# Kernel optimization log

Hardware: AMD Instinct MI355X
Metric: run time of the kernel (lower is better)

Reference implementation:

```python
"""Hybrid bidirectional encoder trunk (Hymba-style parallel head groups).

Each layer:
  h = RMSNorm(x)
  one combined input projection h @ w_in whose columns are split among
    group A: differential attention (4 heads, QK-norm, ALiBi |t-s| penalty)
    group B: bidirectional HGRN2 gated linear recurrence (4 heads, state 128x128,
             one chunkwise scan per direction with separate forget gates / lower bounds)
  x = x + concat(A_out, B_out) @ w_out
  x = x + SwiGLU-MLP with a centred width-3 depthwise convolution between the
          up-projection and the activation

Inputs : x_prompt (BATCH, SEQ, D_MODEL), x_sample (DEC_BATCH, DEC_SEQ, D_MODEL), weights.
Outputs: (y_prompt (BATCH, SEQ, D_MODEL), y_sample (DEC_BATCH, DEC_SEQ, D_MODEL)).
"""
import math
import jax, jax.numpy as jnp
from jax import lax
import numpy as np

D_MODEL = 1024
BATCH = 2
SEQ = 8192
DEPTH = 1
DEC_BATCH = 8
DEC_SEQ = 8192

MIX_WIDTH = D_MODEL
ATTN_WIDTH = MIX_WIDTH // 2
REC_WIDTH = MIX_WIDTH - ATTN_WIDTH
ATTN_HEADS = 4
ATTN_VDIM = ATTN_WIDTH // ATTN_HEADS
ATTN_QKDIM = ATTN_VDIM // 2
REC_HEADS = 4
REC_VDIM = REC_WIDTH // REC_HEADS
D_FF = ((8 * D_MODEL // 3 + 127) // 128) * 128
CONV_WIDTH = 3
Q_BLOCK = 128
CHUNK = 64
NORM_EPS = 1e-6
IN_WIDTH = 3 * ATTN_WIDTH + 5 * REC_WIDTH


def rms_norm(x, w, eps=NORM_EPS):
    x32 = x.astype(jnp.float32)
    y = x32 * lax.rsqrt(jnp.mean(x32 * x32, axis=-1, keepdims=True) + eps)
    return (y * w.astype(jnp.float32)).astype(x.dtype)


def alibi_slopes(n_heads):
    start = 2.0 ** (-8.0 / n_heads)
    return jnp.asarray(np.array([start ** (i + 1) for i in range(n_heads)], dtype=np.float32))


def diff_attention(q, k, v, lam, slopes):
    """q, k: (B,H,2,L,dk) f32; v: (B,H,L,dv) f32; returns (B,L,H,dv).
    Two softmax maps per head (same ALiBi bias), weights = p1 - lam * p2."""
    B, H, _, L, dk = q.shape
    nb = L // Q_BLOCK
    qb = q.reshape(B, H, 2, nb, Q_BLOCK, dk).transpose(3, 0, 1, 2, 4, 5)
    qpos = jnp.arange(L, dtype=jnp.int32).reshape(nb, Q_BLOCK)
    kpos = jnp.arange(L, dtype=jnp.int32)
    scale = dk ** -0.5

    def block(args):
        qblk, pos = args
        s = jnp.einsum('bhjqd,bhjkd->bhjqk', qblk, k) * scale
        dist = jnp.abs(pos[:, None] - kpos[None, :]).astype(jnp.float32)
        s = s - slopes[None, :, None, None, None] * dist[None, None, None]
        p = jax.nn.softmax(s, axis=-1)
        a = p[:, :, 0] - lam * p[:, :, 1]
        return jnp.einsum('bhqk,bhkv->bhqv', a, v)

    o = lax.map(block, (qb, qpos))
    return o.transpose(1, 0, 3, 2, 4).reshape(B, L, H, -1)


def gla_chunk_scan(q, k, v, logf):
    """Chunkwise gated linear recurrence with per-key-dim decay.
    S_t = diag(f_t) S_{t-1} + k_t v_t^T,  o_t = S_t^T q_t.
    q, k, logf: (B,H,L,K); v: (B,H,L,V); all f32. Returns (B,H,L,V)."""
    B, H, L, K = q.shape
    V = v.shape[-1]
    n = L // CHUNK

    def to_chunks(t):
        return t.reshape(B, H, n, CHUNK, t.shape[-1]).transpose(2, 0, 1, 3, 4)

    mask = jnp.tril(jnp.ones((CHUNK, CHUNK), dtype=bool))

    def step(S, xs):
        qc, kc, vc, lfc = xs
        G = jnp.cumsum(lfc, axis=-2)
        o_inter = jnp.einsum('bhtk,bhkv->bhtv', qc * jnp.exp(G), S)
        diff = G[:, :, :, None, :] - G[:, :, None, :, :]
        decay = jnp.exp(jnp.where(mask[:, :, None], diff, -jnp.inf))
        A = jnp.einsum('bhtk,bhsk,bhtsk->bhts', qc, kc, decay)
        o_intra = jnp.einsum('bhts,bhsv->bhtv', A, vc)
        G_last = G[:, :, -1:, :]
        S_new = (jnp.exp(G_last[:, :, 0, :])[..., None] * S
                 + jnp.einsum('bhsk,bhsv->bhkv', kc * jnp.exp(G_last - G), vc))
        return S_new, o_inter + o_intra

    S0 = jnp.zeros((B, H, K, V), jnp.float32)
    _, o = lax.scan(step, S0, (to_chunks(q), to_chunks(k), to_chunks(v), to_chunks(logf)))
    return o.transpose(1, 2, 0, 3, 4).reshape(B, H, L, V)


def encoder_layer(x, l, norm_mix_w, w_in, q_norm_w, k_norm_w, lambda_q1, lambda_k1,
                  lambda_q2, lambda_k2, attn_out_norm_w, lb_fwd, lb_bwd, rec_out_norm_w,
                  w_out, norm_ffn_w, w_up, conv_w, conv_b, w_down):
    f32 = jnp.float32
    B, L, _ = x.shape
    h = rms_norm(x, norm_mix_w)
    proj = h @ w_in
    sizes = [ATTN_WIDTH] * 3 + [REC_WIDTH] * 5
    idx = np.cumsum(sizes)[:-1].tolist()
    aq, ak, av, rq, rf_f, rf_b, ri, rg = jnp.split(proj, idx, axis=-1)

    aq = rms_norm(aq.reshape(B, L, ATTN_HEADS, 2, ATTN_QKDIM), q_norm_w)
    ak = rms_norm(ak.reshape(B, L, ATTN_HEADS, 2, ATTN_QKDIM), k_norm_w)
    aq = aq.transpose(0, 2, 3, 1, 4).astype(f32)
    ak = ak.transpose(0, 2, 3, 1, 4).astype(f32)
    av = av.reshape(B, L, ATTN_HEADS, ATTN_VDIM).transpose(0, 2, 1, 3).astype(f32)
    lam_init = 0.8 - 0.6 * math.exp(-0.3 * l)
    lam = (jnp.exp(jnp.sum(lambda_q1.astype(f32) * lambda_k1.astype(f32)))
           - jnp.exp(jnp.sum(lambda_q2.astype(f32) * lambda_k2.astype(f32))) + lam_init)
    ao = diff_attention(aq, ak, av, lam, alibi_slopes(ATTN_HEADS))
    ao = rms_norm(ao, attn_out_norm_w) * (1.0 - lam_init)
    ao = ao.reshape(B, L, ATTN_WIDTH).astype(x.dtype)

    def heads(t):
        return t.reshape(B, L, REC_HEADS, -1).transpose(0, 2, 1, 3).astype(f32)

    rq_h = heads(jax.nn.silu(rq))
    ri_h = heads(ri)

    def direction(f_logits, lb_table, reverse):
        lb = jnp.cumsum(jax.nn.softmax(lb_table.astype(f32), axis=0), axis=0)[l]
        f = heads(lb + (1.0 - lb) * jax.nn.sigmoid(f_logits.astype(f32)))
        logf = jnp.log(f)
        kk = 1.0 - f
        qq, vv = rq_h, ri_h
        if reverse:
            qq, kk, vv, logf = (jnp.flip(t, axis=2) for t in (qq, kk, vv, logf))
        o = gla_chunk_scan(qq, kk, vv, logf)
        return jnp.flip(o, axis=2) if reverse else o

    ro = direction(rf_f, lb_fwd, False) + direction(rf_b, lb_bwd, True)
    ro = ro.transpose(0, 2, 1, 3)
    ro = rms_norm(ro, rec_out_norm_w) * jax.nn.silu(
        rg.reshape(B, L, REC_HEADS, REC_VDIM).astype(f32))
    ro = ro.reshape(B, L, REC_WIDTH).astype(x.dtype)

    x = x + jnp.concatenate([ao, ro], axis=-1) @ w_out

    h = rms_norm(x, norm_ffn_w)
    u = h @ w_up
    pad = CONV_WIDTH // 2
    u_pad = jnp.pad(u, ((0, 0), (pad, pad), (0, 0)))
    c = conv_b
    for j in range(CONV_WIDTH):
        c = c + u_pad[:, j:j + L] * conv_w[j]
    gate, up = jnp.split(c, 2, axis=-1)
    x = x + (jax.nn.silu(gate) * up) @ w_down
    return x


def setup_inputs(seed: int = 0) -> dict:
    key = jax.random.key(seed)
    ks = jax.random.split(key, 24)
    f32 = jnp.float32

    def nrm(k, shape, scale):
        return jax.random.normal(k, shape, f32) * scale

    return {
        "x_prompt": nrm(ks[0], (BATCH, SEQ, D_MODEL), 1.0),
        "x_sample": nrm(ks[1], (DEC_BATCH, DEC_SEQ, D_MODEL), 1.0),
        "norm_mix_w": 1.0 + nrm(ks[2], (DEPTH, D_MODEL), 0.02),
        "w_in": nrm(ks[3], (DEPTH, D_MODEL, IN_WIDTH), D_MODEL ** -0.5),
        "q_norm_w": 1.0 + nrm(ks[4], (DEPTH, ATTN_QKDIM), 0.02),
        "k_norm_w": 1.0 + nrm(ks[5], (DEPTH, ATTN_QKDIM), 0.02),
        "lambda_q1": nrm(ks[6], (DEPTH, ATTN_QKDIM), 0.1),
        "lambda_k1": nrm(ks[7], (DEPTH, ATTN_QKDIM), 0.1),
        "lambda_q2": nrm(ks[8], (DEPTH, ATTN_QKDIM), 0.1),
        "lambda_k2": nrm(ks[9], (DEPTH, ATTN_QKDIM), 0.1),
        "attn_out_norm_w": 1.0 + nrm(ks[10], (DEPTH, ATTN_VDIM), 0.02),
        "lb_fwd": nrm(ks[11], (DEPTH + 1, REC_WIDTH), 0.5),
        "lb_bwd": nrm(ks[12], (DEPTH + 1, REC_WIDTH), 0.5),
        "rec_out_norm_w": 1.0 + nrm(ks[13], (DEPTH, REC_VDIM), 0.02),
        "w_out": nrm(ks[14], (DEPTH, MIX_WIDTH, D_MODEL), MIX_WIDTH ** -0.5),
        "norm_ffn_w": 1.0 + nrm(ks[15], (DEPTH, D_MODEL), 0.02),
        "w_up": nrm(ks[16], (DEPTH, D_MODEL, 2 * D_FF), D_MODEL ** -0.5),
        "conv_w": nrm(ks[17], (DEPTH, CONV_WIDTH, 2 * D_FF), CONV_WIDTH ** -0.5),
        "conv_b": nrm(ks[18], (DEPTH, 2 * D_FF), 0.02),
        "w_down": nrm(ks[19], (DEPTH, D_FF, D_MODEL), D_FF ** -0.5),
    }


def run_trunk(x, norm_mix_w, w_in, q_norm_w, k_norm_w, lambda_q1, lambda_k1, lambda_q2,
              lambda_k2, attn_out_norm_w, lb_fwd, lb_bwd, rec_out_norm_w, w_out,
              norm_ffn_w, w_up, conv_w, conv_b, w_down):
    for l in range(DEPTH):
        x = encoder_layer(x, l, norm_mix_w[l], w_in[l], q_norm_w[l], k_norm_w[l],
                          lambda_q1[l], lambda_k1[l], lambda_q2[l], lambda_k2[l],
                          attn_out_norm_w[l], lb_fwd, lb_bwd, rec_out_norm_w[l], w_out[l],
                          norm_ffn_w[l], w_up[l], conv_w[l], conv_b[l], w_down[l])
    return x


def reference(x_prompt, x_sample, norm_mix_w, w_in, q_norm_w, k_norm_w, lambda_q1,
              lambda_k1, lambda_q2, lambda_k2, attn_out_norm_w, lb_fwd, lb_bwd,
              rec_out_norm_w, w_out, norm_ffn_w, w_up, conv_w, conv_b, w_down):
    y_prompt = run_trunk(x_prompt, norm_mix_w, w_in, q_norm_w, k_norm_w, lambda_q1,
                         lambda_k1, lambda_q2, lambda_k2, attn_out_norm_w, lb_fwd, lb_bwd,
                         rec_out_norm_w, w_out, norm_ffn_w, w_up, conv_w, conv_b, w_down)
    y_sample = run_trunk(x_sample, norm_mix_w, w_in, q_norm_w, k_norm_w, lambda_q1,
                         lambda_k1, lambda_q2, lambda_k2, attn_out_norm_w, lb_fwd, lb_bwd,
                         rec_out_norm_w, w_out, norm_ffn_w, w_up, conv_w, conv_b, w_down)
    return (y_prompt, y_sample)
```

## Files before the change

kernel.hip:

```cpp
#include <hip/hip_runtime.h>
#include <hip/hip_cooperative_groups.h>
#include <cstdio>
#include <cstdint>
namespace cg = cooperative_groups;

namespace pg8 {
#define PG8_LAS __attribute__((address_space(3)))
typedef unsigned short bf16_t;
typedef short bf16x8 __attribute__((ext_vector_type(8)));
typedef float f32x4 __attribute__((ext_vector_type(4)));
typedef unsigned u32x4 __attribute__((ext_vector_type(4)));
constexpr int BM = 256, BK = 64, HALF = 128, HTB = HALF * BK * 2  , STAGE_BYTES = 8 * HTB, NXCD = 8, WGM = 8;

__host__ __device__ __forceinline__ int lds_byte(int r, int c) { const int st = (r >> 4) * 2 + (c >> 5), rr = r & 15, cc = c & 31, ob = rr * 64 + cc * 2; return st * 1024 + (ob ^ (((ob >> 9) & 1) << 5)); }
__host__ __device__ __forceinline__ void stage_rc(int b, int& R, int& C) { const int st = b / 1024, sb = b % 1024, swz = sb ^ (((sb >> 9) & 1) << 5); R = (st >> 1) * 16 + swz / 64; C = (st & 1) * 32 + (swz % 64) / 2; }
__host__ __device__ __forceinline__ int perm32(int rho) { const int n = rho >> 4, i = rho & 15; return 8 * (i >> 2) + 4 * n + (i & 3); }

struct Unit { int pm, pn; };
struct Gemm { const bf16_t* A; const bf16_t* Bt; int M, N, K; };

struct StaticOrder {
    int nM, nN, nwg, G, c;
    __host__ __device__ void init(int M, int N, int G_, int c_) { nM = M / BM; nN = N / BM; nwg = nM * nN; G = G_; c = c_; }
    __host__ __device__ bool next(int i, Unit& u) const {
        const long L = (long)i * G + c; if (L >= nwg) return false;
        int wgid = (int)L; { const int q = nwg / NXCD, r = nwg % NXCD, xcd = wgid % NXCD, off = wgid / NXCD; wgid = (xcd < r ? xcd * (q + 1) : r * (q + 1) + (xcd - r) * q) + off; }
        const int nig = WGM * nN, gid = wgid / nig, fm = gid * WGM, gsz = (nM - fm) < WGM ? (nM - fm) : WGM;
        u.pm = fm + ((wgid % nig) % gsz); u.pn = (wgid % nig) / gsz; return true;
    }
    int ovl = 0;
    __device__ __forceinline__ long arow(const Unit& u) const { return ovl ? (long)(u.pm / 33) * 8192 + 254 * (u.pm % 33) - 1 : (long)u.pm * BM; }
    __device__ __forceinline__ void a_ready(const Unit&) const {}
    __device__ __forceinline__ void done(const Unit&) const {}
};

__device__ __forceinline__ unsigned cvt_pk_bf16(float lo, float hi) { unsigned r; asm volatile("v_cvt_pk_bf16_f32 %0, %1, %2" : "=v"(r) : "v"(lo), "v"(hi)); return r; }
typedef float f32x2 __attribute__((ext_vector_type(2)));
template <class Epi, class Sched, bool ALIGN_EPI = false, bool SP2 = false>
__device__ __forceinline__ void gemm_phase(PG8_LAS unsigned char* lds, const Gemm g, const Sched& S, const Epi& E) {
    int tid = threadIdx.x; asm volatile("" : "+v"(tid));
    const int wid = __builtin_amdgcn_readfirstlane(tid >> 6), lane = tid & 63, wr = wid >> 2, wc = wid & 3, fr = lane & 15, fq = lane >> 4;
    const int K = g.K, nt = K / BK;
    unsigned voffA[2], voffB[2];
#pragma unroll
    for (int i = 0; i < 2; ++i) { int R, C; stage_rc(tid * 16 + i * 8192, R, C); const int Rb = Epi::PERM ? ((R & ~31) + perm32(R & 31)) : R;
        const int Ra = S.ovl ? ((R & ~63) + 4 * (R & 15) + ((R >> 4) & 3)) : R;
        voffA[i] = (unsigned)(Ra * K + C) * 2u; voffB[i] = (unsigned)(Rb * K + C) * 2u; }
    const size_t kstep = (size_t)(BK * 2);
    const size_t hstep = (size_t)HALF * K * 2;
    const size_t tstep = 2 * hstep;
    const unsigned ldsw = (unsigned)wid * 1024u;
    const int aoff = lds_byte(wr * 64 + fr, fq * 8), boff = lds_byte(wc * 32 + fr, fq * 8);
#define PG8_SA(b, h) (((b) * 2 + (h)) * HTB)
#define PG8_SB(b, h) ((4 + (b) * 2 + (h)) * HTB)
#define PG8_STAGE(bufoff, gbase, voff) do { _Pragma("unroll") for (int _i = 0; _i < 2; ++_i) \
        __builtin_amdgcn_global_load_lds((const unsigned*)((const char*)(gbase) + (voff)[_i]), (PG8_LAS unsigned*)(lds + (bufoff) + ldsw + _i * 8192), 16, 0, 0); } while (0)
#define PG8_LDA(dst, b, h) do { _Pragma("unroll") for (int m = 0; m < 4; ++m) _Pragma("unroll") for (int k = 0; k < 2; ++k) dst[m][k] = *(const PG8_LAS bf16x8*)(lds + PG8_SA(b, h) + aoff + m * 2048 + k * 1024); } while (0)
#define PG8_LDB(dst, b, h) do { _Pragma("unroll") for (int n = 0; n < 2; ++n) _Pragma("unroll") for (int k = 0; k < 2; ++k) dst[n][k] = *(const PG8_LAS bf16x8*)(lds + PG8_SB(b, h) + boff + n * 2048 + k * 1024); } while (0)
#define PG8_MMA(ai, bj, At, Bt) do { __builtin_amdgcn_s_setprio(1); _Pragma("unroll") for (int m = 0; m < 4; ++m) _Pragma("unroll") for (int n = 0; n < 2; ++n) _Pragma("unroll") for (int k = 0; k < 2; ++k) \
        acc[ai][bj][m][n] = __builtin_amdgcn_mfma_f32_16x16x32_bf16(Bt[n][k], At[m][k], acc[ai][bj][m][n], 0, 0, 0); __builtin_amdgcn_s_setprio(0); } while (0)
#define PG8_WAIT_V(n) asm volatile("s_waitcnt vmcnt(" #n ")" ::: "memory")
#define PG8_WAIT_L(n) asm volatile("s_waitcnt lgkmcnt(" #n ")" ::: "memory")
#define PG8_BAR __builtin_amdgcn_s_barrier()
#define PG8_SCHED __builtin_amdgcn_sched_barrier(0)
    Unit cur, nxt; int ui = 0;
    if (!S.next(0, cur)) return;
    f32x4 acc[2][2][4][2];
#pragma unroll
    for (int a = 0; a < 2; ++a)
#pragma unroll
        for (int b = 0; b < 2; ++b)
#pragma unroll
            for (int m = 0; m < 4; ++m)
#pragma unroll
                for (int n = 0; n < 2; ++n) acc[a][b][m][n] = (f32x4){0.f, 0.f, 0.f, 0.f};
    bf16x8 At[4][2], B0[2][2], B1[2][2];
    const long rowb = (long)K * 2;
    const char* cA = (const char*)g.A + S.arow(cur) * rowb; const char* cB = (const char*)g.Bt + (size_t)cur.pn * tstep;
    S.a_ready(cur);
    if constexpr (SP2) {
        PG8_STAGE(PG8_SB(0, 0), cB, voffB); PG8_STAGE(PG8_SB(0, 1), cB + hstep, voffB); PG8_STAGE(PG8_SA(0, 0), cA, voffA); PG8_STAGE(PG8_SA(0, 1), cA + hstep, voffA);
        if (wr == 1) PG8_BAR;
        PG8_WAIT_V(2); PG8_BAR;
        PG8_STAGE(PG8_SB(1, 0), cB + kstep, voffB); PG8_STAGE(PG8_SA(1, 0), cA + kstep, voffA); PG8_STAGE(PG8_SB(1, 1), cB + hstep + kstep, voffB);
        PG8_WAIT_V(6); PG8_BAR;
    } else {
        PG8_STAGE(PG8_SB(0, 0), cB, voffB); PG8_STAGE(PG8_SA(0, 0), cA, voffA); PG8_STAGE(PG8_SB(0, 1), cB + hstep, voffB); PG8_STAGE(PG8_SA(0, 1), cA + hstep, voffA);
        if (wr == 1) PG8_BAR;
        PG8_WAIT_V(4); PG8_BAR;
        PG8_STAGE(PG8_SB(1, 0), cB + kstep, voffB); PG8_STAGE(PG8_SA(1, 0), cA + kstep, voffA); PG8_STAGE(PG8_SB(1, 1), cB + hstep + kstep, voffB);
        PG8_WAIT_V(6); PG8_BAR;
    }
    for (;;) {
        const bool has_next = S.next(ui + 1, nxt);
        const char* nA = has_next ? (const char*)g.A + S.arow(nxt) * rowb : cA; const char* nB = has_next ? (const char*)g.Bt + (size_t)nxt.pn * tstep : cB;
        for (int t = 0; t < nt; t += 2) {
            const bool last = (t == nt - 2);
            const char* a1 = cA + (size_t)(t + 1) * kstep;
            const char* a2 = last ? nA : cA + (size_t)(t + 2) * kstep; const char* b2 = last ? nB : cB + (size_t)(t + 2) * kstep;
            const char* a3 = a2 + kstep; const char* b3 = b2 + kstep;
            if (last && has_next) S.a_ready(nxt);
            if constexpr (SP2) {
            PG8_LDB(B0, 0, 0); PG8_LDB(B1, 0, 1); PG8_SCHED; PG8_LDA(At, 0, 0); PG8_STAGE(PG8_SA(1, 1), a1 + hstep, voffA);
            PG8_WAIT_V(8); PG8_WAIT_L(0); PG8_BAR; PG8_MMA(0, 0, At, B0); PG8_MMA(0, 1, At, B1); PG8_BAR; PG8_SCHED;
            PG8_LDA(At, 0, 1); PG8_STAGE(PG8_SB(0, 0), b2, voffB); PG8_STAGE(PG8_SB(0, 1), b2 + hstep, voffB); PG8_STAGE(PG8_SA(0, 0), a2, voffA);
            PG8_WAIT_V(8); PG8_WAIT_L(0); PG8_BAR; PG8_MMA(1, 0, At, B0); PG8_MMA(1, 1, At, B1); PG8_BAR; PG8_SCHED;
            PG8_LDB(B0, 1, 0); PG8_LDB(B1, 1, 1); PG8_SCHED; PG8_LDA(At, 1, 0); PG8_STAGE(PG8_SA(0, 1), a2 + hstep, voffA);
            PG8_WAIT_V(8); PG8_WAIT_L(0); PG8_BAR; PG8_MMA(0, 0, At, B0); PG8_MMA(0, 1, At, B1); PG8_BAR; PG8_SCHED;
            PG8_LDA(At, 1, 1); PG8_STAGE(PG8_SB(1, 0), b3, voffB); PG8_STAGE(PG8_SB(1, 1), b3 + hstep, voffB); PG8_STAGE(PG8_SA(1, 0), a3, voffA);
            PG8_WAIT_V(8); PG8_WAIT_L(0); PG8_BAR; PG8_MMA(1, 0, At, B0); PG8_MMA(1, 1, At, B1); PG8_BAR; PG8_SCHED;
            } else {
            PG8_LDB(B0, 0, 0); PG8_SCHED; PG8_LDA(At, 0, 0); PG8_STAGE(PG8_SA(1, 1), a1 + hstep, voffA);
            PG8_WAIT_L(8); PG8_BAR; PG8_WAIT_L(0); PG8_MMA(0, 0, At, B0); PG8_BAR; PG8_SCHED;
            PG8_LDB(B1, 0, 1); PG8_STAGE(PG8_SB(0, 0), b2, voffB);
            PG8_BAR; PG8_WAIT_L(0); PG8_MMA(0, 1, At, B1); PG8_BAR;
            PG8_LDA(At, 0, 1); PG8_STAGE(PG8_SA(0, 0), a2, voffA);
            PG8_BAR; PG8_WAIT_L(0); PG8_MMA(1, 0, At, B0); PG8_BAR; PG8_SCHED;
            PG8_STAGE(PG8_SB(0, 1), b2 + hstep, voffB);
            PG8_WAIT_V(6); PG8_BAR; PG8_MMA(1, 1, At, B1); PG8_BAR;
            PG8_LDB(B0, 1, 0); PG8_SCHED; PG8_LDA(At, 1, 0); PG8_STAGE(PG8_SA(0, 1), a2 + hstep, voffA);
            PG8_WAIT_L(8); PG8_BAR; PG8_WAIT_L(0); PG8_MMA(0, 0, At, B0); PG8_BAR; PG8_SCHED;
            PG8_LDB(B1, 1, 1); PG8_STAGE(PG8_SB(1, 0), b3, voffB);
            PG8_BAR; PG8_WAIT_L(0); PG8_MMA(0, 1, At, B1); PG8_BAR;
            PG8_LDA(At, 1, 1); PG8_STAGE(PG8_SA(1, 0), a3, voffA);
            PG8_BAR; PG8_WAIT_L(0); PG8_MMA(1, 0, At, B0); PG8_BAR; PG8_SCHED;
            PG8_STAGE(PG8_SB(1, 1), b3 + hstep, voffB);
            PG8_WAIT_V(6); PG8_BAR; PG8_MMA(1, 1, At, B1); PG8_BAR;
            }
        }
        if constexpr (ALIGN_EPI) { if (wr == 0) PG8_BAR; }
        if constexpr (!Epi::AFTER_DRAIN) { E(acc, cur, wr, wc, fr, fq); S.done(cur); }
        if (!has_next) break;
#pragma unroll
        for (int a = 0; a < 2; ++a)
#pragma unroll
            for (int b = 0; b < 2; ++b)
#pragma unroll
                for (int m = 0; m < 4; ++m)
#pragma unroll
                    for (int n = 0; n < 2; ++n) acc[a][b][m][n] = (f32x4){0.f, 0.f, 0.f, 0.f};
        cur = nxt; cA = nA; cB = nB; ++ui;
        if constexpr (ALIGN_EPI) { if (wr == 1) PG8_BAR; }
    }
    PG8_WAIT_V(0);
    if constexpr (!ALIGN_EPI) { if (wr == 0) PG8_BAR; }
    PG8_BAR;
    if constexpr (Epi::AFTER_DRAIN) { E.fused(acc, cur, wr, wc, fr, fq, lds, wid, lane); S.done(cur); }
#undef PG8_SA
#undef PG8_SB
#undef PG8_STAGE
#undef PG8_LDA
#undef PG8_LDB
#undef PG8_MMA
#undef PG8_WAIT_V
#undef PG8_WAIT_L
#undef PG8_BAR
#undef PG8_SCHED
}
}

constexpr int DM = 1024, SEQL = 8192, NSEQ = 10, MTOK = NSEQ * SEQL, INW = 4096, DFF = 2816, DFF2 = 5632, NHEAD = 4;
constexpr int MPROMPT = 2 * SEQL;
constexpr float NORM_EPS = 1e-6f;
constexpr float LOG2E = 1.4426950408889634f;
typedef unsigned short bf16_t;
typedef short bf16x8 __attribute__((ext_vector_type(8)));
typedef short s16x4 __attribute__((ext_vector_type(4)));
typedef float f32x4 __attribute__((ext_vector_type(4)));
typedef float f32x16 __attribute__((ext_vector_type(16)));
typedef unsigned u32x4 __attribute__((ext_vector_type(4)));
typedef unsigned u32x2 __attribute__((ext_vector_type(2)));
typedef float f32x2 __attribute__((ext_vector_type(2)));
#define LAS __attribute__((address_space(3)))

constexpr size_t MiB = 1u << 20;
constexpr size_t WS_CTL = 0;
constexpr size_t WS_WIN = 1 * MiB;
constexpr size_t WS_WOUT = 9 * MiB;
constexpr size_t WS_WUP = 11 * MiB;
constexpr size_t WS_WDOWN = 22 * MiB;
constexpr size_t WS_XN = 32 * MiB;
constexpr size_t WS_PROJ = 192 * MiB;
constexpr size_t WS_OF = 832 * MiB;
constexpr size_t WS_OB = 912 * MiB;
constexpr size_t WS_U = 192 * MiB;
constexpr size_t WS_ACT = 192 * MiB;
constexpr size_t WS_END = 992 * MiB;
constexpr int NSLAB = 2, SLABROWS = MTOK / NSLAB;

constexpr int LDS_BYTES = 143360;
constexpr int LDS_MISC = 131072 + 8192;

__device__ __forceinline__ unsigned cvtpk(float lo, float hi) { unsigned r; asm("v_cvt_pk_bf16_f32 %0, %1, %2" : "=v"(r) : "v"(lo), "v"(hi)); return r; }
__device__ __forceinline__ float bf_lo(unsigned u) { return __uint_as_float(u << 16); }
__device__ __forceinline__ float bf_hi(unsigned u) { return __uint_as_float(u & 0xffff0000u); }
__device__ __forceinline__ float ex2(float x) { return __builtin_amdgcn_exp2f(x); }
__device__ __forceinline__ float lg2(float x) { return __builtin_amdgcn_logf(x); }
__device__ __forceinline__ float rcpf(float x) { return __builtin_amdgcn_rcpf(x); }
__device__ __forceinline__ float siluf(float x) { return x * rcpf(1.f + ex2(-x * LOG2E)); }
__device__ __forceinline__ float wave_sum(float v) {
#pragma unroll
    for (int o = 1; o < 64; o <<= 1) v += __shfl_xor(v, o);
    return v;
// ... 120 lines not shown
                const size_t ro = (size_t)(r0 + ai * 128 + m * 16) * DM + col0;
#pragma unroll
                for (int bj = 0; bj < 2; ++bj)
#pragma unroll
                    for (int n = 0; n < 2; ++n) {
                        const f32x4 r = *(const f32x4*)(rb + ro + bj * 128 + 4 * n);
                        const pg8::f32x4 a = acc[ai][bj][m][n];
                        f32x4 o; o[0] = r[0] + a[0]; o[1] = r[1] + a[1]; o[2] = r[2] + a[2]; o[3] = r[3] + a[3];
                        *(f32x4*)(ob + ro + bj * 128 + 4 * n) = o;
                    }
            }
    }
};

struct EpiResidB {
    static constexpr bool PERM = true, AFTER_DRAIN = false;
    const float* xp; const float* xs; bf16_t* X1B;
    __device__ __forceinline__ void operator()(const pg8::f32x4 (&acc)[2][2][4][2], const pg8::Unit& u, int wr, int wc, int fr, int fq) const {
        const int rowt = u.pm * 256;
        const float* rb = xrow_ptr(xp, xs, rowt);
        bf16_t* ob = X1B + (size_t)rowt * DM;
        int r0 = wr * 64 + fr, col0 = u.pn * 256 + wc * 32 + 8 * fq;
        asm volatile("" : "+v"(r0), "+v"(col0));
#pragma unroll
        for (int ai = 0; ai < 2; ++ai)
#pragma unroll
            for (int m = 0; m < 4; ++m) {
                const size_t ro = (size_t)(r0 + ai * 128 + m * 16) * DM + col0;
#pragma unroll
                for (int bj = 0; bj < 2; ++bj) {
                    const f32x4 ra = *(const f32x4*)(rb + ro + bj * 128), rc = *(const f32x4*)(rb + ro + bj * 128 + 4);
                    const pg8::f32x4 a = acc[ai][bj][m][0], c = acc[ai][bj][m][1];
                    u32x4 w; w.x = cvtpk(ra[0] + a[0], ra[1] + a[1]); w.y = cvtpk(ra[2] + a[2], ra[3] + a[3]); w.z = cvtpk(rc[0] + c[0], rc[1] + c[1]); w.w = cvtpk(rc[2] + c[2], rc[3] + c[3]);
                    *(u32x4*)(ob + ro + bj * 128) = w;
                }
            }
    }
};
struct EpiFinal {
    static constexpr bool PERM = true, AFTER_DRAIN = false;
    const bf16_t* X1B; float* out;
    __device__ __forceinline__ void operator()(const pg8::f32x4 (&acc)[2][2][4][2], const pg8::Unit& u, int wr, int wc, int fr, int fq) const {
        const int rowt = u.pm * 256;
        const bf16_t* rb = X1B + (size_t)rowt * DM;
        float* ob = out + (size_t)rowt * DM;
        int r0 = wr * 64 + fr, col0 = u.pn * 256 + wc * 32 + 8 * fq;
        asm volatile("" : "+v"(r0), "+v"(col0));
#pragma unroll
        for (int ai = 0; ai < 2; ++ai)
#pragma unroll
            for (int m = 0; m < 4; ++m) {
                const size_t ro = (size_t)(r0 + ai * 128 + m * 16) * DM + col0;
#pragma unroll
                for (int bj = 0; bj < 2; ++bj) {
                    const u32x4 r = *(const u32x4*)(rb + ro + bj * 128);
                    const pg8::f32x4 a = acc[ai][bj][m][0], c = acc[ai][bj][m][1];
                    f32x4 o0, o1;
                    o0[0] = bf_lo(r.x) + a[0]; o0[1] = bf_hi(r.x) + a[1]; o0[2] = bf_lo(r.y) + a[2]; o0[3] = bf_hi(r.y) + a[3];
                    o1[0] = bf_lo(r.z) + c[0]; o1[1] = bf_hi(r.z) + c[1]; o1[2] = bf_lo(r.w) + c[2]; o1[3] = bf_hi(r.w) + c[3];
                    *(f32x4*)(ob + ro + bj * 128) = o0; *(f32x4*)(ob + ro + bj * 128 + 4) = o1;
                }
            }
    }
};

#define DPP_SHR1 0x111
#define DPP_SHL1 0x101
#define DPP_ROR1 0x121
#define DPP_ROR15 0x12F
__device__ __forceinline__ float dppf(float old, float src, const int ctrl_sel) {
    int r;
    if (ctrl_sel == 0) r = __builtin_amdgcn_update_dpp(__float_as_int(old), __float_as_int(src), DPP_SHR1, 0xf, 0xf, false);
    else if (ctrl_sel == 1) r = __builtin_amdgcn_update_dpp(__float_as_int(old), __float_as_int(src), DPP_SHL1, 0xf, 0xf, false);
    else if (ctrl_sel == 2) r = __builtin_amdgcn_update_dpp(__float_as_int(old), __float_as_int(src), DPP_ROR1, 0xf, 0xf, false);
    else r = __builtin_amdgcn_update_dpp(__float_as_int(old), __float_as_int(src), DPP_ROR15, 0xf, 0xf, false);
    return __int_as_float(r);
}
struct EpiConvAct {
    static constexpr bool PERM = true, AFTER_DRAIN = false;
    bf16_t* ACT; const float* cw; const float* cb; PG8_LAS float* ex;
    __device__ __forceinline__ void operator()(const pg8::f32x4 (&acc)[2][2][4][2], const pg8::Unit& u, int wr, int wc, int fr, int fq) const {
        int seq = u.pm / 33, pt = u.pm % 33;
        asm volatile("" : "+s"(seq), "+s"(pt));
        const int t0 = 254 * pt - 1;
        int cl = wc * 32 + 8 * fq;
        asm volatile("" : "+v"(cl));
#pragma unroll
        for (int ai = 0; ai < 2; ++ai) { const int g = ai * 2 + wr;
            if (fr == 0) {
#pragma unroll
                for (int bj = 0; bj < 2; ++bj)
#pragma unroll
                    for (int n = 0; n < 2; ++n) *(PG8_LAS pg8::f32x4*)(ex + ((g * 2 + 0) * 2 + bj) * 128 + cl + 4 * n) = acc[ai][bj][0][n]; }
            if (fr == 15) {
#pragma unroll
                for (int bj = 0; bj < 2; ++bj)
#pragma unroll
                    for (int n = 0; n < 2; ++n) *(PG8_LAS pg8::f32x4*)(ex + ((g * 2 + 1) * 2 + bj) * 128 + cl + 4 * n) = acc[ai][bj][3][n]; }
        }
        asm volatile("s_waitcnt lgkmcnt(0)" ::: "memory"); __builtin_amdgcn_s_barrier();
        const int chb = u.pn * 128 + cl;
#pragma unroll
        for (int n = 0; n < 2; ++n) {
            const int ch = chb + 4 * n;
            const f32x4 bg = *(const f32x4*)(cb + ch), bu = *(const f32x4*)(cb + DFF + ch);
            const f32x4 g0 = *(const f32x4*)(cw + ch), g1 = *(const f32x4*)(cw + DFF2 + ch), g2 = *(const f32x4*)(cw + 2 * DFF2 + ch);
            const f32x4 u0 = *(const f32x4*)(cw + DFF + ch), u1 = *(const f32x4*)(cw + DFF2 + DFF + ch), u2 = *(const f32x4*)(cw + 2 * DFF2 + DFF + ch);
#pragma unroll
            for (int ai = 0; ai < 2; ++ai) { const int g = ai * 2 + wr;
#pragma unroll
                for (int m = 0; m < 4; ++m) {
                    const int row = 64 * g + 4 * fr + m, t = t0 + row;
                    pg8::f32x4 pb[2], nb[2];
                    if (m == 0) {
#pragma unroll
                        for (int bj = 0; bj < 2; ++bj) pb[bj] = *(const PG8_LAS pg8::f32x4*)(ex + ((((g + 3) & 3) * 2 + 1) * 2 + bj) * 128 + cl + 4 * n);
                    }
                    if (m == 3) {
#pragma unroll
                        for (int bj = 0; bj < 2; ++bj) nb[bj] = *(const PG8_LAS pg8::f32x4*)(ex + ((((g + 1) & 3) * 2 + 0) * 2 + bj) * 128 + cl + 4 * n);
                    }
                    const bool keep = (row >= 1) && (row <= 254) && (t < SEQL);
                    float o4[4];
#pragma unroll
                    for (int e = 0; e < 4; ++e) {
                        float cv[2];
#pragma unroll
                        for (int bj = 0; bj < 2; ++bj) {
                            const float X = acc[ai][bj][m][n][e];
                            float pv = (m > 0) ? acc[ai][bj][m > 0 ? m - 1 : 0][n][e] : dppf(pb[bj][e], acc[ai][bj][3][n][e], 0);
                            float nv = (m < 3) ? acc[ai][bj][m < 3 ? m + 1 : 3][n][e] : dppf(nb[bj][e], acc[ai][bj][0][n][e], 1);
                            pv = (t == 0) ? 0.f : pv; nv = (t == SEQL - 1) ? 0.f : nv;
                            cv[bj] = bj == 0 ? bg[e] + g0[e] * pv + g1[e] * X + g2[e] * nv : bu[e] + u0[e] * pv + u1[e] * X + u2[e] * nv;
                        }
                        o4[e] = siluf(cv[0]) * cv[1];
                    }
                    if (keep) { u32x2 w; w.x = cvtpk(o4[0], o4[1]); w.y = cvtpk(o4[2], o4[3]); *(u32x2*)(ACT + ((size_t)seq * SEQL + t) * DFF + ch) = w; }
                }
            }
        }
    }
};

__device__ __forceinline__ void p0_transpose_item(const float* W, int K, int N, bf16_t* WT, LAS float* scr, int item, int lane, bool perm_up = false) {
    const int nblk = N / 32, kb = item / nblk, nb = item % nblk, k0 = 64 * kb, n0 = 32 * nb;
#pragma unroll 8
    for (int i = 0; i < 32; ++i) { const int kk = 2 * i + (lane >> 5); scr[kk * 33 + (lane & 31)] = W[(size_t)(k0 + kk) * N + n0 + (lane & 31)]; }
    asm volatile("s_waitcnt lgkmcnt(0)" ::: "memory");
    const int c = lane & 7;
#pragma unroll
    for (int j = 0; j < 4; ++j) { const int n = (lane >> 3) + 8 * j; const LAS float* s = scr + (8 * c) * 33 + n;
        u32x4 o; o.x = cvtpk(s[0 * 33], s[1 * 33]); o.y = cvtpk(s[2 * 33], s[3 * 33]); o.z = cvtpk(s[4 * 33], s[5 * 33]); o.w = cvtpk(s[6 * 33], s[7 * 33]);
        int nd = n0 + n; if (perm_up) { const int hf = nd / DFF, rr = nd - hf * DFF; nd = (rr >> 7) * 256 + hf * 128 + (rr & 127); }
        *(u32x4*)(WT + (size_t)nd * K + k0 + 8 * c) = o; }
    asm volatile("s_waitcnt lgkmcnt(0)" ::: "memory");
}
__device__ __forceinline__ void rms_row2_to_bf16(const float* xrow0, const float* xrow1, const float* w, bf16_t* orow0, bf16_t* orow1, int lane) {
    const f32x4* xr0 = (const f32x4*)xrow0 + lane; const f32x4* xr1 = (const f32x4*)xrow1 + lane; const f32x4* wr = (const f32x4*)w + lane;
    f32x4 v0[4], v1[4]; float s0 = 0.f, s1 = 0.f;
#pragma unroll
    for (int j = 0; j < 4; ++j) { v0[j] = xr0[64 * j]; v1[j] = xr1[64 * j]; }
#pragma unroll
    for (int j = 0; j < 4; ++j) { s0 += (v0[j][0] * v0[j][0] + v0[j][1] * v0[j][1]) + (v0[j][2] * v0[j][2] + v0[j][3] * v0[j][3]); s1 += (v1[j][0] * v1[j][0] + v1[j][1] * v1[j][1]) + (v1[j][2] * v1[j][2] + v1[j][3] * v1[j][3]); }
    const float r0 = __builtin_amdgcn_rsqf(wave_sum(s0) * (1.f / DM) + NORM_EPS), r1 = __builtin_amdgcn_rsqf(wave_sum(s1) * (1.f / DM) + NORM_EPS);
    u32x2* o0 = (u32x2*)orow0 + lane; u32x2* o1 = (u32x2*)orow1 + lane;
#pragma unroll
    for (int j = 0; j < 4; ++j) { const f32x4 ww = wr[64 * j]; u32x2 o;
        o.x = cvtpk(v0[j][0] * r0 * ww[0], v0[j][1] * r0 * ww[1]); o.y = cvtpk(v0[j][2] * r0 * ww[2], v0[j][3] * r0 * ww[3]); o0[64 * j] = o;
        o.x = cvtpk(v1[j][0] * r1 * ww[0], v1[j][1] * r1 * ww[1]); o.y = cvtpk(v1[j][2] * r1 * ww[2], v1[j][3] * r1 * ww[3]); o1[64 * j] = o; }
}
__device__ __forceinline__ void rms_rowb2_to_bf16(const bf16_t* xrow0, const bf16_t* xrow1, const float* w, bf16_t* orow0, bf16_t* orow1, int lane) {
    const u32x4 a0 = *((const u32x4*)xrow0 + lane), a1 = *((const u32x4*)xrow0 + 64 + lane), b0 = *((const u32x4*)xrow1 + lane), b1 = *((const u32x4*)xrow1 + 64 + lane);
    float va[16], vb[16]; float s0 = 0.f, s1 = 0.f;
#pragma unroll
    for (int e = 0; e < 4; ++e) { va[2 * e] = bf_lo(a0[e]); va[2 * e + 1] = bf_hi(a0[e]); va[8 + 2 * e] = bf_lo(a1[e]); va[8 + 2 * e + 1] = bf_hi(a1[e]);
        vb[2 * e] = bf_lo(b0[e]); vb[2 * e + 1] = bf_hi(b0[e]); vb[8 + 2 * e] = bf_lo(b1[e]); vb[8 + 2 * e + 1] = bf_hi(b1[e]); }
#pragma unroll
    for (int e = 0; e < 16; ++e) { s0 += va[e] * va[e]; s1 += vb[e] * vb[e]; }
    const float r0 = __builtin_amdgcn_rsqf(wave_sum(s0) * (1.f / DM) + NORM_EPS), r1 = __builtin_amdgcn_rsqf(wave_sum(s1) * (1.f / DM) + NORM_EPS);
    const f32x4 w0 = *((const f32x4*)w + 2 * lane), w1 = *((const f32x4*)w + 2 * lane + 1), w2 = *((const f32x4*)w + 128 + 2 * lane), w3 = *((const f32x4*)w + 128 + 2 * lane + 1);
    u32x4 o;
    o.x = cvtpk(va[0] * r0 * w0[0], va[1] * r0 * w0[1]); o.y = cvtpk(va[2] * r0 * w0[2], va[3] * r0 * w0[3]); o.z = cvtpk(va[4] * r0 * w1[0], va[5] * r0 * w1[1]); o.w = cvtpk(va[6] * r0 * w1[2], va[7] * r0 * w1[3]);
    *((u32x4*)orow0 + lane) = o;
    o.x = cvtpk(va[8] * r0 * w2[0], va[9] * r0 * w2[1]); o.y = cvtpk(va[10] * r0 * w2[2], va[11] * r0 * w2[3]); o.z = cvtpk(va[12] * r0 * w3[0], va[13] * r0 * w3[1]); o.w = cvtpk(va[14] * r0 * w3[2], va[15] * r0 * w3[3]);
    *((u32x4*)orow0 + 64 + lane) = o;
    o.x = cvtpk(vb[0] * r1 * w0[0], vb[1] * r1 * w0[1]); o.y = cvtpk(vb[2] * r1 * w0[2], vb[3] * r1 * w0[3]); o.z = cvtpk(vb[4] * r1 * w1[0], vb[5] * r1 * w1[1]); o.w = cvtpk(vb[6] * r1 * w1[2], vb[7] * r1 * w1[3]);
    *((u32x4*)orow1 + lane) = o;
    o.x = cvtpk(vb[8] * r1 * w2[0], vb[9] * r1 * w2[1]); o.y = cvtpk(vb[10] * r1 * w2[2], vb[11] * r1 * w2[3]); o.z = cvtpk(vb[12] * r1 * w3[0], vb[13] * r1 * w3[1]); o.w = cvtpk(vb[14] * r1 * w3[2], vb[15] * r1 * w3[3]);
    *((u32x4*)orow1 + 64 + lane) = o;
}

namespace att {
constexpr int KVBLK = 64, LDK = INW;
constexpr int SHM_V = KVBLK * 128 * 2, SHM_K = KVBLK * 128 * 2;
constexpr float THR2 = 11.5f;
#ifndef ATT_SDEPTH
#define ATT_SDEPTH 2
#endif
constexpr int SDEPTH = ATT_SDEPTH;
#define KSWZ(row, colB) ((row) * 256 + ((colB) ^ (((row) & 7) << 4)))
#define SBAR() __builtin_amdgcn_sched_barrier(0)
__device__ __forceinline__ int crow(int r, int hi) { return (r & 3) + 8 * (r >> 2) + 4 * hi; }
__device__ __forceinline__ unsigned cvtpkv(float lo, float hi) { unsigned r; asm volatile("v_cvt_pk_bf16_f32 %0, %1, %2" : "=v"(r) : "v"(lo), "v"(hi)); return r; }

__device__ __forceinline__ void partialSM(f32x16& p0, f32x16& p1, float dq, float c2) {
#pragma unroll
  for (int r = 0; r < 16; ++r) { p0[r] = fmaf(-c2, fabsf(dq - (float)((r & 3) + 8 * (r >> 2))), p0[r]); p1[r] = fmaf(-c2, fabsf(dq - (float)(32 + (r & 3) + 8 * (r >> 2))), p1[r]); }
#pragma unroll
  for (int r = 0; r < 16; ++r) p0[r] = __builtin_amdgcn_exp2f(p0[r]);
}
__device__ __forceinline__ void finishSM(f32x16& p0, f32x16& p1, float& l_reg, bf16x8& pa0, bf16x8& pa1, bf16x8& pa2, bf16x8& pa3) {
#pragma unroll
  for (int r = 0; r < 16; ++r) p1[r] = __builtin_amdgcn_exp2f(p1[r]);
  float ps = 0;
#pragma unroll
// ... 526 lines not shown
```

Measured before the change: 4.082 ms.

## Split conv-epilogue halo per warp row to drop LDS exchange and barrier

Changes the overlapped A-row mapping in the up-projection GEMM so each 128-row warp-row half carries its own one-row halo. Tiles now advance 252 rows instead of 254, and each half loads a 128-row slab at stride 126. The fused depthwise-conv epilogue can then take neighbour rows purely from registers via DPP, removing the LDS halo exchange and its barrier. The cost is a little more redundant GEMM work per tile (4 halo rows instead of 2), and the tile count stays at 33 per sequence, which must still cover 8192 rows.

```diff
diff --git a/kernel.hip b/kernel.hip
--- a/kernel.hip
+++ b/kernel.hip
@@ -29,7 +29,7 @@
         u.pm = fm + ((wgid % nig) % gsz); u.pn = (wgid % nig) / gsz; return true;
     }
     int ovl = 0;
-    __device__ __forceinline__ long arow(const Unit& u) const { return ovl ? (long)(u.pm / 33) * 8192 + 254 * (u.pm % 33) - 1 : (long)u.pm * BM; }
+    __device__ __forceinline__ long arow(const Unit& u) const { return ovl ? (long)(u.pm / 33) * 8192 + 252 * (u.pm % 33) - 1 : (long)u.pm * BM; }
     __device__ __forceinline__ void a_ready(const Unit&) const {}
     __device__ __forceinline__ void done(const Unit&) const {}
 };
@@ -44,11 +44,12 @@
     unsigned voffA[2], voffB[2];
 #pragma unroll
     for (int i = 0; i < 2; ++i) { int R, C; stage_rc(tid * 16 + i * 8192, R, C); const int Rb = Epi::PERM ? ((R & ~31) + perm32(R & 31)) : R;
-        const int Ra = S.ovl ? ((R & ~63) + 4 * (R & 15) + ((R >> 4) & 3)) : R;
+        const int Ra = S.ovl ? (126 * (R >> 6) + 4 * (R & 15) + ((R >> 4) & 3)) : R;
         voffA[i] = (unsigned)(Ra * K + C) * 2u; voffB[i] = (unsigned)(Rb * K + C) * 2u; }
     const size_t kstep = (size_t)(BK * 2);
     const size_t hstep = (size_t)HALF * K * 2;
     const size_t tstep = 2 * hstep;
+    const size_t hstepA = S.ovl ? (size_t)64 * K * 2 : hstep;
     const unsigned ldsw = (unsigned)wid * 1024u;
     const int aoff = lds_byte(wr * 64 + fr, fq * 8), boff = lds_byte(wc * 32 + fr, fq * 8);
 #define PG8_SA(b, h) (((b) * 2 + (h)) * HTB)
@@ -79,13 +80,13 @@
     const char* cA = (const char*)g.A + S.arow(cur) * rowb; const char* cB = (const char*)g.Bt + (size_t)cur.pn * tstep;
     S.a_ready(cur);
     if constexpr (SP2) {
-        PG8_STAGE(PG8_SB(0, 0), cB, voffB); PG8_STAGE(PG8_SB(0, 1), cB + hstep, voffB); PG8_STAGE(PG8_SA(0, 0), cA, voffA); PG8_STAGE(PG8_SA(0, 1), cA + hstep, voffA);
+        PG8_STAGE(PG8_SB(0, 0), cB, voffB); PG8_STAGE(PG8_SB(0, 1), cB + hstep, voffB); PG8_STAGE(PG8_SA(0, 0), cA, voffA); PG8_STAGE(PG8_SA(0, 1), cA + hstepA, voffA);
         if (wr == 1) PG8_BAR;
         PG8_WAIT_V(2); PG8_BAR;
         PG8_STAGE(PG8_SB(1, 0), cB + kstep, voffB); PG8_STAGE(PG8_SA(1, 0), cA + kstep, voffA); PG8_STAGE(PG8_SB(1, 1), cB + hstep + kstep, voffB);
         PG8_WAIT_V(6); PG8_BAR;
     } else {
-        PG8_STAGE(PG8_SB(0, 0), cB, voffB); PG8_STAGE(PG8_SA(0, 0), cA, voffA); PG8_STAGE(PG8_SB(0, 1), cB + hstep, voffB); PG8_STAGE(PG8_SA(0, 1), cA + hstep, voffA);
+        PG8_STAGE(PG8_SB(0, 0), cB, voffB); PG8_STAGE(PG8_SA(0, 0), cA, voffA); PG8_STAGE(PG8_SB(0, 1), cB + hstep, voffB); PG8_STAGE(PG8_SA(0, 1), cA + hstepA, voffA);
         if (wr == 1) PG8_BAR;
         PG8_WAIT_V(4); PG8_BAR;
         PG8_STAGE(PG8_SB(1, 0), cB + kstep, voffB); PG8_STAGE(PG8_SA(1, 0), cA + kstep, voffA); PG8_STAGE(PG8_SB(1, 1), cB + hstep + kstep, voffB);
@@ -101,16 +102,16 @@
             const char* a3 = a2 + kstep; const char* b3 = b2 + kstep;
             if (last && has_next) S.a_ready(nxt);
             if constexpr (SP2) {
-            PG8_LDB(B0, 0, 0); PG8_LDB(B1, 0, 1); PG8_SCHED; PG8_LDA(At, 0, 0); PG8_STAGE(PG8_SA(1, 1), a1 + hstep, voffA);
+            PG8_LDB(B0, 0, 0); PG8_LDB(B1, 0, 1); PG8_SCHED; PG8_LDA(At, 0, 0); PG8_STAGE(PG8_SA(1, 1), a1 + hstepA, voffA);
             PG8_WAIT_V(8); PG8_WAIT_L(0); PG8_BAR; PG8_MMA(0, 0, At, B0); PG8_MMA(0, 1, At, B1); PG8_BAR; PG8_SCHED;
             PG8_LDA(At, 0, 1); PG8_STAGE(PG8_SB(0, 0), b2, voffB); PG8_STAGE(PG8_SB(0, 1), b2 + hstep, voffB); PG8_STAGE(PG8_SA(0, 0), a2, voffA);
             PG8_WAIT_V(8); PG8_WAIT_L(0); PG8_BAR; PG8_MMA(1, 0, At, B0); PG8_MMA(1, 1, At, B1); PG8_BAR; PG8_SCHED;
-            PG8_LDB(B0, 1, 0); PG8_LDB(B1, 1, 1); PG8_SCHED; PG8_LDA(At, 1, 0); PG8_STAGE(PG8_SA(0, 1), a2 + hstep, voffA);
+            PG8_LDB(B0, 1, 0); PG8_LDB(B1, 1, 1); PG8_SCHED; PG8_LDA(At, 1, 0); PG8_STAGE(PG8_SA(0, 1), a2 + hstepA, voffA);
             PG8_WAIT_V(8); PG8_WAIT_L(0); PG8_BAR; PG8_MMA(0, 0, At, B0); PG8_MMA(0, 1, At, B1); PG8_BAR; PG8_SCHED;
             PG8_LDA(At, 1, 1); PG8_STAGE(PG8_SB(1, 0), b3, voffB); PG8_STAGE(PG8_SB(1, 1), b3 + hstep, voffB); PG8_STAGE(PG8_SA(1, 0), a3, voffA);
             PG8_WAIT_V(8); PG8_WAIT_L(0); PG8_BAR; PG8_MMA(1, 0, At, B0); PG8_MMA(1, 1, At, B1); PG8_BAR; PG8_SCHED;
             } else {
-            PG8_LDB(B0, 0, 0); PG8_SCHED; PG8_LDA(At, 0, 0); PG8_STAGE(PG8_SA(1, 1), a1 + hstep, voffA);
+            PG8_LDB(B0, 0, 0); PG8_SCHED; PG8_LDA(At, 0, 0); PG8_STAGE(PG8_SA(1, 1), a1 + hstepA, voffA);
             PG8_WAIT_L(8); PG8_BAR; PG8_WAIT_L(0); PG8_MMA(0, 0, At, B0); PG8_BAR; PG8_SCHED;
             PG8_LDB(B1, 0, 1); PG8_STAGE(PG8_SB(0, 0), b2, voffB);
             PG8_BAR; PG8_WAIT_L(0); PG8_MMA(0, 1, At, B1); PG8_BAR;
@@ -118,7 +119,7 @@
             PG8_BAR; PG8_WAIT_L(0); PG8_MMA(1, 0, At, B0); PG8_BAR; PG8_SCHED;
             PG8_STAGE(PG8_SB(0, 1), b2 + hstep, voffB);
             PG8_WAIT_V(6); PG8_BAR; PG8_MMA(1, 1, At, B1); PG8_BAR;
-            PG8_LDB(B0, 1, 0); PG8_SCHED; PG8_LDA(At, 1, 0); PG8_STAGE(PG8_SA(0, 1), a2 + hstep, voffA);
+            PG8_LDB(B0, 1, 0); PG8_SCHED; PG8_LDA(At, 1, 0); PG8_STAGE(PG8_SA(0, 1), a2 + hstepA, voffA);
             PG8_WAIT_L(8); PG8_BAR; PG8_WAIT_L(0); PG8_MMA(0, 0, At, B0); PG8_BAR; PG8_SCHED;
             PG8_LDB(B1, 1, 1); PG8_STAGE(PG8_SB(1, 0), b3, voffB);
             PG8_BAR; PG8_WAIT_L(0); PG8_MMA(0, 1, At, B1); PG8_BAR;
@@ -405,23 +406,9 @@
     __device__ __forceinline__ void operator()(const pg8::f32x4 (&acc)[2][2][4][2], const pg8::Unit& u, int wr, int wc, int fr, int fq) const {
         int seq = u.pm / 33, pt = u.pm % 33;
         asm volatile("" : "+s"(seq), "+s"(pt));
-        const int t0 = 254 * pt - 1;
+        const int t0 = 252 * pt - 1 + 126 * wr;
         int cl = wc * 32 + 8 * fq;
         asm volatile("" : "+v"(cl));
-#pragma unroll
-        for (int ai = 0; ai < 2; ++ai) { const int g = ai * 2 + wr;
-            if (fr == 0) {
-#pragma unroll
-                for (int bj = 0; bj < 2; ++bj)
-#pragma unroll
-                    for (int n = 0; n < 2; ++n) *(PG8_LAS pg8::f32x4*)(ex + ((g * 2 + 0) * 2 + bj) * 128 + cl + 4 * n) = acc[ai][bj][0][n]; }
-            if (fr == 15) {
-#pragma unroll
-                for (int bj = 0; bj < 2; ++bj)
-#pragma unroll
-                    for (int n = 0; n < 2; ++n) *(PG8_LAS pg8::f32x4*)(ex + ((g * 2 + 1) * 2 + bj) * 128 + cl + 4 * n) = acc[ai][bj][3][n]; }
-        }
-        asm volatile("s_waitcnt lgkmcnt(0)" ::: "memory"); __builtin_amdgcn_s_barrier();
         const int chb = u.pn * 128 + cl;
 #pragma unroll
         for (int n = 0; n < 2; ++n) {
@@ -430,20 +417,11 @@
             const f32x4 g0 = *(const f32x4*)(cw + ch), g1 = *(const f32x4*)(cw + DFF2 + ch), g2 = *(const f32x4*)(cw + 2 * DFF2 + ch);
             const f32x4 u0 = *(const f32x4*)(cw + DFF + ch), u1 = *(const f32x4*)(cw + DFF2 + DFF + ch), u2 = *(const f32x4*)(cw + 2 * DFF2 + DFF + ch);
 #pragma unroll
-            for (int ai = 0; ai < 2; ++ai) { const int g = ai * 2 + wr;
+            for (int ai = 0; ai < 2; ++ai) {
 #pragma unroll
                 for (int m = 0; m < 4; ++m) {
-                    const int row = 64 * g + 4 * fr + m, t = t0 + row;
-                    pg8::f32x4 pb[2], nb[2];
-                    if (m == 0) {
-#pragma unroll
-                        for (int bj = 0; bj < 2; ++bj) pb[bj] = *(const PG8_LAS pg8::f32x4*)(ex + ((((g + 3) & 3) * 2 + 1) * 2 + bj) * 128 + cl + 4 * n);
-                    }
-                    if (m == 3) {
-#pragma unroll
-                        for (int bj = 0; bj < 2; ++bj) nb[bj] = *(const PG8_LAS pg8::f32x4*)(ex + ((((g + 1) & 3) * 2 + 0) * 2 + bj) * 128 + cl + 4 * n);
-                    }
-                    const bool keep = (row >= 1) && (row <= 254) && (t < SEQL);
+                    const int row = 64 * ai + 4 * fr + m, t = t0 + row;
+                    const bool keep = (row >= 1) && (row <= 126) && (t < SEQL);
                     float o4[4];
 #pragma unroll
                     for (int e = 0; e < 4; ++e) {
@@ -451,9 +429,13 @@
 #pragma unroll
                         for (int bj = 0; bj < 2; ++bj) {
                             const float X = acc[ai][bj][m][n][e];
-                            float pv = (m > 0) ? acc[ai][bj][m > 0 ? m - 1 : 0][n][e] : dppf(pb[bj][e], acc[ai][bj][3][n][e], 0);
-                            float nv = (m < 3) ? acc[ai][bj][m < 3 ? m + 1 : 3][n][e] : dppf(nb[bj][e], acc[ai][bj][0][n][e], 1);
-                            pv = (t == 0) ? 0.f : pv; nv = (t == SEQL - 1) ? 0.f : nv;
+                            float pv, nv;
+                            if (m > 0) pv = acc[ai][bj][m > 0 ? m - 1 : 0][n][e];
+                            else { const float ob = (ai == 1) ? dppf(0.f, acc[0][bj][3][n][e], 2) : 0.f; pv = dppf(ob, acc[ai][bj][3][n][e], 0); }
+                            if (m < 3) nv = acc[ai][bj][m < 3 ? m + 1 : 3][n][e];
+                            else { const float ob = (ai == 0) ? dppf(0.f, acc[1][bj][0][n][e], 3) : 0.f; nv = dppf(ob, acc[ai][bj][0][n][e], 1); }
+                            if (m == 1) pv = (t == 0) ? 0.f : pv;
+                            if (m == 2) nv = (t == SEQL - 1) ? 0.f : nv;
                             cv[bj] = bj == 0 ? bg[e] + g0[e] * pv + g1[e] * X + g2[e] * nv : bu[e] + u0[e] * pv + u1[e] * X + u2[e] * nv;
                         }
                         o4[e] = siluf(cv[0]) * cv[1];
```

New measurement: 4.073 ms. No clear change (-0.2%).
